# Performance work log

Hardware: AMD Instinct MI355X
Metric: run time of the kernel (lower is better)

## Reference

```python
import math
import jax
import jax.numpy as jnp
from jax import lax

D_MODEL = 1024
BATCH = 32
SEQ = 2048
DEPTH = 4

GRID_W = 64
CTX_LEN = 256
N_MIXERS = 4
EPS = 1e-6
ROPE_THETA = 10000.0
Q_BLOCK = 128
NEG_INF = -1e30

MLA_HEADS = 16
MLA_NOPE = 64
MLA_ROPE = 32
MLA_QK = MLA_NOPE + MLA_ROPE
MLA_V = 64
MLA_Q_LORA = 384
MLA_KV_LORA = 256

S5_GROUP = 16
S5_GROUPS = D_MODEL // S5_GROUP
S5_STATE = 64
S5_DT_MIN = 1e-3
S5_DT_MAX = 1e-1

NA_HEADS = 16
NA_HEAD_DIM = D_MODEL // NA_HEADS
NA_WIN_H = 8
NA_WIN_W = 16

GQA_HEADS = 8
GQA_KV_HEADS = 2
GQA_HEAD_DIM = D_MODEL // GQA_HEADS

FFN_HIDDEN = -(-(8 * D_MODEL) // (3 * 256)) * 256


def rmsnorm(x, g):
    xf = x.astype(jnp.float32)
    y = xf * lax.rsqrt(jnp.mean(xf * xf, axis=-1, keepdims=True) + EPS)
    return (y * g.astype(jnp.float32)).astype(x.dtype)


def modulate(x, g, shift, scale):
    return rmsnorm(x, g) * (1 + scale) + shift


def ada_terms(cvec, w, b):
    m = jax.nn.silu(cvec) @ w + b
    return jnp.split(m[..., None, :], 6, axis=-1)


def swiglu(h, w_in, w_out):
    a, b = jnp.split(h @ w_in, 2, axis=-1)
    return (jax.nn.silu(a) * b) @ w_out


def axial_rope_tables(n_tokens, rot_dim):
    t = jnp.arange(n_tokens, dtype=jnp.int32)
    axis_dim = rot_dim // 2
    inv_freq = ROPE_THETA ** (-jnp.arange(0, axis_dim, 2, dtype=jnp.float32) / axis_dim)

    def table(pos):
        ang = pos.astype(jnp.float32)[:, None] * inv_freq[None, :]
        return jnp.cos(ang), jnp.sin(ang)

    return table(t // GRID_W), table(t % GRID_W)


def rotate_pairs(x, cos, sin):
    d2 = x.shape[-1] // 2
    x1, x2 = x[..., :d2], x[..., d2:]
    c, s = cos[:, None, :], sin[:, None, :]
    return jnp.concatenate([x1 * c - x2 * s, x1 * s + x2 * c], axis=-1).astype(x.dtype)


def apply_axial_rope(x, tables):
    (cos_r, sin_r), (cos_c, sin_c) = tables
    half = x.shape[-1] // 2
    return jnp.concatenate([rotate_pairs(x[..., :half], cos_r, sin_r),
                            rotate_pairs(x[..., half:], cos_c, sin_c)], axis=-1)


def ctx_attention(q, k, v):
    B, C, H, dk = q.shape
    Hk = k.shape[2]
    qg = q.reshape(B, C, Hk, H // Hk, dk)
    s = jnp.einsum('bqkgd,bnkd->bkgqn', qg, k).astype(jnp.float32) * (dk ** -0.5)
    p = jax.nn.softmax(s, axis=-1).astype(v.dtype)
    o = jnp.einsum('bkgqn,bnkd->bqkgd', p, v)
    return o.reshape(B, C, H, v.shape[-1])


def latent_attention(q, kc, vc, kl, vl):
    B, S, H, dk = q.shape
    Hk = kl.shape[2]
    G = H // Hk
    dv = vl.shape[-1]
    k = jnp.concatenate([kc, kl], axis=1)
    v = jnp.concatenate([vc, vl], axis=1)
    nb = S // Q_BLOCK
    qb = q.reshape(B, nb, Q_BLOCK, Hk, G, dk).transpose(1, 0, 2, 3, 4, 5)
    scale = dk ** -0.5

    def one_block(qi):
        s = jnp.einsum('bqkgd,bnkd->bkgqn', qi, k).astype(jnp.float32) * scale
        p = jax.nn.softmax(s, axis=-1).astype(v.dtype)
        return jnp.einsum('bkgqn,bnkd->bqkgd', p, v)

    o = lax.map(one_block, qb)
    return o.transpose(1, 0, 2, 3, 4, 5).reshape(B, S, H, dv)


def qk_normed_qkv(h, w_qkv, n_q, n_kv, dh, g_qn, g_kn, tables, need_q):
    B, L, _ = h.shape
    q_cols = n_q * dh
    if need_q:
        z = h @ w_qkv
        q = rmsnorm(z[..., :q_cols].reshape(B, L, n_q, dh), g_qn)
        kv = z[..., q_cols:]
    else:
        q = None
        kv = h @ w_qkv[:, q_cols:]
    k = rmsnorm(kv[..., :n_kv * dh].reshape(B, L, n_kv, dh), g_kn)
    v = kv[..., n_kv * dh:].reshape(B, L, n_kv, dh)
    if tables is not None:
        k = apply_axial_rope(k, tables)
        if need_q:
            q = apply_axial_rope(q, tables)
    return q, k, v


def mla_queries(h, w_in, g_q, w_uq, g_qn, tables):
    B, L, _ = h.shape
    cq = rmsnorm(h @ w_in[:, :MLA_Q_LORA], g_q)
    q = rmsnorm((cq @ w_uq).reshape(B, L, MLA_HEADS, MLA_QK), g_qn)
    if tables is not None:
        q = jnp.concatenate([q[..., :MLA_NOPE], apply_axial_rope(q[..., MLA_NOPE:], tables)], axis=-1)
    return q


def mla_keys_values(h, w_in, g_kv, w_ukv, g_kn, tables):
    B, L, _ = h.shape
    z = h @ w_in[:, MLA_Q_LORA:]
    ckv = rmsnorm(z[..., :MLA_KV_LORA], g_kv)
    k_rope = jnp.broadcast_to(z[..., None, MLA_KV_LORA:], (B, L, MLA_HEADS, MLA_ROPE))
    kv = (ckv @ w_ukv).reshape(B, L, MLA_HEADS, MLA_NOPE + MLA_V)
    k = rmsnorm(jnp.concatenate([kv[..., :MLA_NOPE], k_rope], axis=-1), g_kn)
    if tables is not None:
        k = jnp.concatenate([k[..., :MLA_NOPE], apply_axial_rope(k[..., MLA_NOPE:], tables)], axis=-1)
    return k, kv[..., MLA_NOPE:]


def mla_mixer(hc, hl, w_in, g_q, g_kv, w_uq, w_ukv, g_qn, g_kn, w_o, tables, ctx_out):
    B, S, _ = hl.shape
    kc, vc = mla_keys_values(hc, w_in, g_kv, w_ukv, g_kn, None)
    kl, vl = mla_keys_values(hl, w_in, g_kv, w_ukv, g_kn, tables)
    ql = mla_queries(hl, w_in, g_q, w_uq, g_qn, tables)
    yl = latent_attention(ql, kc, vc, kl, vl).reshape(B, S, MLA_HEADS * MLA_V) @ w_o
    yc = None
    if ctx_out:
        qc = mla_queries(hc, w_in, g_q, w_uq, g_qn, None)
        yc = ctx_attention(qc, kc, vc).reshape(B, hc.shape[1], MLA_HEADS * MLA_V) @ w_o
    return yc, yl


def s5_discretise(a_re, a_im, log_dt, b_re, b_im):
    f32 = jnp.float32
    a_re, a_im = a_re.astype(f32), a_im.astype(f32)
    b_re, b_im = b_re.astype(f32), b_im.astype(f32)
    dt = jnp.exp(log_dt.astype(f32))[:, None]
    mag = jnp.exp(dt * a_re)
    ab_re = mag * jnp.cos(dt * a_im)
    ab_im = mag * jnp.sin(dt * a_im)
    den = a_re * a_re + a_im * a_im
    nr = ab_re - 1.0
    f_re = (nr * a_re + ab_im * a_im) / den
    f_im = (ab_im * a_re - nr * a_im) / den
    bb_re = f_re[..., None] * b_re - f_im[..., None] * b_im
    bb_im = f_re[..., None] * b_im + f_im[..., None] * b_re
    return ab_re, ab_im, bb_re, bb_im


def complex_affine_combine(e1, e2):
    a1r, a1i, b1r, b1i = e1
    a2r, a2i, b2r, b2i = e2
    return (a2r * a1r - a2i * a1i, a2r * a1i + a2i * a1r,
            a2r * b1r - a2i * b1i + b2r, a2r * b1i + a2i * b1r + b2i)


def s5_scan(ab_re, ab_im, bu_re, bu_im, reverse):
    L = bu_re.shape[1]
    a_re = jnp.broadcast_to(ab_re, (1, L) + ab_re.shape)
    a_im = jnp.broadcast_to(ab_im, (1, L) + ab_im.shape)
    _, _, h_re, h_im = lax.associative_scan(complex_affine_combine, (a_re, a_im, bu_re, bu_im),
                                            reverse=reverse, axis=1)
    return h_re, h_im


def s5_drive(u, bb_re, bb_im):
    return (jnp.einsum('blgc,gpc->blgp', u, bb_re), jnp.einsum('blgc,gpc->blgp', u, bb_im))


def s5_readout(h_re, h_im, c_re, c_im):
    return jnp.einsum('blgp,gcp->blgc', h_re, c_re) - jnp.einsum('blgp,gcp->blgc', h_im, c_im)


def s5_glu(y, w_glu):
    g = jax.nn.gelu(y)
    a, b = jnp.split(g @ w_glu, 2, axis=-1)
    return a * jax.nn.sigmoid(b)


def s5_mixer(hc, hl, a_re, a_im, log_dt, b_re, b_im, c_re, c_im, d_skip, w_glu, ctx_out):
    f32 = jnp.float32
    B, S, D = hl.shape
    C = hc.shape[1]
    uc = hc.astype(f32).reshape(B, C, S5_GROUPS, S5_GROUP)
    ul = hl.astype(f32).reshape(B, S, S5_GROUPS, S5_GROUP)
    yl = d_skip.astype(f32) * hl.astype(f32)
    yc = d_skip.astype(f32) * hc.astype(f32) if ctx_out else None
    for direction in range(2):
        reverse = direction == 1
        ab_re, ab_im, bb_re, bb_im = s5_discretise(a_re[direction], a_im[direction], log_dt[direction],
                                                   b_re[direction], b_im[direction])
        cr, ci = c_re[direction].astype(f32), c_im[direction].astype(f32)
        bc_re, bc_im = s5_drive(uc, bb_re, bb_im)
        sc_re, sc_im = s5_scan(ab_re, ab_im, bc_re, bc_im, reverse)
        edge_c = 0 if reverse else C - 1
        h0_re, h0_im = sc_re[:, edge_c], sc_im[:, edge_c]
        bl_re, bl_im = s5_drive(ul, bb_re, bb_im)
        edge_l = S - 1 if reverse else 0
        bl_re = bl_re.at[:, edge_l].add(ab_re * h0_re - ab_im * h0_im)
        bl_im = bl_im.at[:, edge_l].add(ab_re * h0_im + ab_im * h0_re)
        sl_re, sl_im = s5_scan(ab_re, ab_im, bl_re, bl_im, reverse)
        yl = yl + s5_readout(sl_re, sl_im, cr, ci).reshape(B, S, D)
        if ctx_out:
            yc = yc + s5_readout(sc_re, sc_im, cr, ci).reshape(B, C, D)
    out_l = s5_glu(yl.astype(hl.dtype), w_glu)
    out_c = s5_glu(yc.astype(hc.dtype), w_glu) if ctx_out else None
    return out_c, out_l


def na_mixer(hc, hl, w_qkv, g_qn, g_kn, rpb, w_o, ctx_out):
    B, S, _ = hl.shape
    rows = S // GRID_W
    kh = min(NA_WIN_H, rows)
    qc, kc, vc = qk_normed_qkv(hc, w_qkv, NA_HEADS, NA_HEADS, NA_HEAD_DIM, g_qn, g_kn, None, ctx_out)
    ql, kl, vl = qk_normed_qkv(hl, w_qkv, NA_HEADS, NA_HEADS, NA_HEAD_DIM, g_qn, g_kn, None, True)
    grid = (B, rows, GRID_W, NA_HEADS, NA_HEAD_DIM)
    q_grid, k_grid, v_grid = ql.reshape(grid), kl.reshape(grid), vl.reshape(grid)
    j = jnp.arange(GRID_W)
    col_start = jnp.clip(j - NA_WIN_W // 2, 0, GRID_W - NA_WIN_W)
    col_ok = (j[None, :] >= col_start[:, None]) & (j[None, :] < col_start[:, None] + NA_WIN_W)
    col_idx = jnp.clip(j[None, :] - j[:, None] + NA_WIN_W - 1, 0, 2 * NA_WIN_W - 2)
    key_ok = jnp.broadcast_to(col_ok[:, None, :], (GRID_W, kh, GRID_W)).reshape(GRID_W, kh * GRID_W)
# ... rest of the reference not shown
```

## Files before the change

### kernel.hip

```cpp
#include <hip/hip_runtime.h>
#include <hip/hip_cooperative_groups.h>
#include <cstdio>
#include <cstring>
namespace cg = cooperative_groups;

#define DI __device__ __forceinline__
#define LAS __attribute__((address_space(3)))
typedef unsigned short bf16_t;
typedef short bf16x8 __attribute__((ext_vector_type(8)));
typedef short s16x4 __attribute__((ext_vector_type(4)));
typedef float f32x4 __attribute__((ext_vector_type(4)));
typedef float f32x16 __attribute__((ext_vector_type(16)));
typedef unsigned u32x4 __attribute__((ext_vector_type(4)));
typedef unsigned u32x2 __attribute__((ext_vector_type(2)));
typedef __bf16 bf2_t __attribute__((ext_vector_type(2)));
typedef float f2_t __attribute__((ext_vector_type(2)));

constexpr int NB = 32, SEQ = 2048, CTXL = 256, TT = 2304, NR = NB * TT, DM = 1024, FH = 2816;
constexpr float EPS = 1e-6f, LOG2E = 1.4426950408889634f, L2_10000 = 13.287712379549449f;
constexpr int LDS_BYTES = 133120 + 64;

enum { I_X, I_C, I_CTX, I_CCTX, I_ADAW, I_ADAB, I_NMIX, I_NFFN, I_FWIN, I_FWOUT,
       I_MWIN, I_MGQ, I_MGKV, I_MWUQ, I_MWUKV, I_MGQN, I_MGKN, I_MWO,
       I_SARE, I_SAIM, I_SLDT, I_SBRE, I_SBIM, I_SCRE, I_SCIM, I_SD, I_SWGLU,
// ... 272 lines not shown
    pg8::Gemm g{A, Bt, NR, N, K, lda};
    pg8::gemm_phase<Epi>(lds, g, S, E);
}

struct WDesc { const float* src; bf16_t* dst; int K, N, Nout, half; const float* kscale; };
DI WDesc wdesc_of(const Params& p, int m) {
    unsigned char* ws = p.ws;
    if (m < 4) return WDesc{p.in[I_FWIN] + (size_t)m * 1024 * 5632, (bf16_t*)(ws + OFF_WFI + m * SZ_WFI), 1024, 5632, 5632, 2816, nullptr};
    if (m < 8) return WDesc{p.in[I_FWOUT] + (size_t)(m - 4) * 2816 * 1024, (bf16_t*)(ws + OFF_WFO + (m - 4) * SZ_WFO), 2816, 1024, 1024, 0, nullptr};
    switch (m) {
        case 8: return WDesc{p.in[I_MWIN], (bf16_t*)(ws + OFF_WMI), 1024, 672, 768, 0, nullptr};
        case 9: return WDesc{p.in[I_MWUQ], (bf16_t*)(ws + OFF_WUQ), 384, 1536, 1536, 0, p.in[I_MGQ]};
        case 10: return WDesc{p.in[I_MWUKV], (bf16_t*)(ws + OFF_WUKV), 256, 2048, 2048, 0, p.in[I_MGKV]};
        case 11: return WDesc{p.in[I_MWO], (bf16_t*)(ws + OFF_WMO), 1024, 1024, 1024, 0, nullptr};
        case 12: return WDesc{p.in[I_SWGLU], (bf16_t*)(ws + OFF_WGLU), 1024, 2048, 2048, 1024, nullptr};
        case 13: return WDesc{p.in[I_NWQKV], (bf16_t*)(ws + OFF_WNQ), 1024, 3072, 3072, 0, nullptr};
        case 14: return WDesc{p.in[I_NWO], (bf16_t*)(ws + OFF_WNO), 1024, 1024, 1024, 0, nullptr};
        case 15: return WDesc{p.in[I_GWQKV], (bf16_t*)(ws + OFF_WGQ), 1024, 1536, 1536, 0, nullptr};
        default: return WDesc{p.in[I_GWO], (bf16_t*)(ws + OFF_WGO), 1024, 1024, 1024, 0, nullptr};
    }
}
DI void prep_tile(LAS float* tile, const WDesc w, int tidx, int lane) {
    const int ntk = w.K / 64;
    const int kt = tidx % ntk, nt = tidx / ntk;
    const int n0 = nt * 64;
    int scol = n0;
    if (w.half) { const int t256 = n0 >> 8, ww = n0 & 255; scol = (ww >= 128 ? w.half : 0) + t256 * 128 + (ww & 127); }
    const int c4 = (lane & 15) * 4;
    f32x4 v[16];
#pragma unroll
    for (int i = 0; i < 16; ++i) {
        const int r = (lane >> 4) + 4 * i;
        v[i] = (f32x4){0.f, 0.f, 0.f, 0.f};
        if (scol + c4 < w.N) v[i] = *(const f32x4*)(w.src + (size_t)(kt * 64 + r) * w.N + scol + c4);
    }
#pragma unroll
    for (int i = 0; i < 16; ++i) {
        const int r = (lane >> 4) + 4 * i;
        f32x4 x = v[i];
        if (w.kscale) x *= w.kscale[kt * 64 + r];
#pragma unroll
        for (int j = 0; j < 4; ++j) tile[r * 65 + c4 + j] = x[j];
    }
    bf16_t* d = w.dst + (size_t)(n0 + lane) * w.K + kt * 64;
#pragma unroll
    for (int q = 0; q < 8; ++q) {
        float f[8];
#pragma unroll
        for (int k = 0; k < 8; ++k) f[k] = tile[(q * 8 + k) * 65 + lane];
        *(u32x4*)(d + q * 8) = pack8(f);
    }
}

DI void ada_item(const Params& p, float* ADA, int item, int lane) {
    const int layer = item / 192, n0 = (item - layer * 192) * 32;
    const int r = lane & 31, kh = lane >> 5;
    const float* W = p.in[I_ADAW] + (size_t)layer * 1024 * 6144 + n0 + r;
    const float* cb = p.in[I_C] + r * 1024 + kh * 8;
    const float* cc = p.in[I_CCTX] + kh * 8;
    f32x16 acc;
#pragma unroll
    for (int i = 0; i < 16; ++i) acc[i] = 0.f;
    float accc = 0.f;
    for (int k0 = 0; k0 < 1024; k0 += 32) {
        float wv[16], cv[16], xv[16];
#pragma unroll
        for (int h2 = 0; h2 < 2; ++h2) {
            const f32x4 c0 = *(const f32x4*)(cb + k0 + h2 * 16), c1 = *(const f32x4*)(cb + k0 + h2 * 16 + 4);
            const f32x4 x0 = *(const f32x4*)(cc + k0 + h2 * 16), x1 = *(const f32x4*)(cc + k0 + h2 * 16 + 4);
#pragma unroll
            for (int u = 0; u < 4; ++u) { cv[h2 * 8 + u] = c0[u]; cv[h2 * 8 + 4 + u] = c1[u]; xv[h2 * 8 + u] = x0[u]; xv[h2 * 8 + 4 + u] = x1[u]; }
#pragma unroll
            for (int u = 0; u < 8; ++u) wv[h2 * 8 + u] = W[(size_t)(k0 + h2 * 16 + kh * 8 + u) * 6144];
        }
#pragma unroll
        for (int u = 0; u < 16; ++u) {
            acc = __builtin_amdgcn_mfma_f32_32x32x2f32(silu_f(cv[u]), wv[u], acc, 0, 0, 0);
            accc += silu_f(xv[u]) * wv[u];
        }
    }
    accc += __shfl_xor(accc, 32);
    const float bias = p.in[I_ADAB][layer * 6144 + n0 + r];
#pragma unroll
    for (int i = 0; i < 16; ++i) {
        const int v = (i & 3) + 8 * (i >> 2) + 4 * kh;
        ADA[((size_t)layer * 33 + v) * 6144 + n0 + r] = acc[i] + bias;
    }
    if (kh == 0) ADA[((size_t)layer * 33 + 32) * 6144 + n0 + r] = accc + bias;
}

DI void phase0(LAS unsigned char* lds, const Params& p, float* ADA, unsigned* counter) {
    const int TIDX = otid();
    const int wave = __builtin_amdgcn_readfirstlane(TIDX >> 6), lane = TIDX & 63;
    LAS float* tile = (LAS float*)(lds + wave * 16640);
    constexpr int NADA = 4 * 192;
    for (;;) {
        int item = 0;
        if (lane == 0) item = (int)atomicAdd(counter, 1u);
        item = __builtin_amdgcn_readfirstlane(item);
        if (item < NADA) { ada_item(p, ADA, item, lane); continue; }
        int t = item - NADA, m = 0;
        bool found = false;
        for (m = 0; m < 17; ++m) {
            const WDesc w = wdesc_of(p, m);
            const int nt = (w.K / 64) * (w.Nout / 64);
            if (t < nt) { prep_tile(tile, w, t, lane); found = true; break; }
            t -= nt;
        }
        if (!found) break;
    }
}

DI void norm_phase(const float* lat_in, const float* ctx_in, float* lat_out, float* ctx_out, bool copy, const float* g,
                   const float* ada, int shidx, bf16_t* H, bool skipctx) {
    const int TIDX = otid(); const int BIDX = obid(); (void)TIDX; (void)BIDX;
    const int wave = TIDX >> 6, lane = TIDX & 63;
    for (int row = BIDX * 8 + wave; row < NR; row += gridDim.x * 8) {
        const int b = row / TT, t = row - b * TT;
        if (skipctx && t < CTXL) continue;
        const size_t ro = t < CTXL ? ((size_t)(b * CTXL + t) << 10) : ((size_t)(b * SEQ + t - CTXL) << 10);
        const float* src = (t < CTXL ? ctx_in : lat_in) + ro;
        const float* sh = ada + (size_t)(t < CTXL ? 32 : b) * 6144 + shidx * 1024;
        const float* sc = sh + 1024;
        f32x4 a[4];
        a[0] = *(const f32x4*)(src + lane * 8); a[1] = *(const f32x4*)(src + lane * 8 + 4);
        a[2] = *(const f32x4*)(src + 512 + lane * 8); a[3] = *(const f32x4*)(src + 512 + lane * 8 + 4);
        float ss = 0.f;
#pragma unroll
        for (int i = 0; i < 4; ++i)
#pragma unroll
            for (int j = 0; j < 4; ++j) ss += a[i][j] * a[i][j];
        ss = wsum(ss);
        const float r = rsqrtf(ss * (1.f / 1024.f) + EPS);
        if (copy) {
            float* dst = (t < CTXL ? ctx_out : lat_out) + ro;
            *(f32x4*)(dst + lane * 8) = a[0]; *(f32x4*)(dst + lane * 8 + 4) = a[1];
            *(f32x4*)(dst + 512 + lane * 8) = a[2]; *(f32x4*)(dst + 512 + lane * 8 + 4) = a[3];
        }
#pragma unroll
        for (int hf = 0; hf < 2; ++hf) {
            const int c0 = hf * 512 + lane * 8;
            float y[8];
#pragma unroll
            for (int q = 0; q < 2; ++q) {
                const f32x4 gv = *(const f32x4*)(g + c0 + q * 4), sv = *(const f32x4*)(sc + c0 + q * 4), hv = *(const f32x4*)(sh + c0 + q * 4);
#pragma unroll
                for (int j = 0; j < 4; ++j) y[q * 4 + j] = a[hf * 2 + q][j] * r * gv[j] * (1.f + sv[j]) + hv[j];
            }
            *(u32x4*)(H + ((size_t)row << 10) + c0) = pack8(y);
        }
    }
}

DI void mla_rope8(float* v, int sub, int s) {
    const float pos = (float)((sub < 2) ? (s >> 6) : (s & 63));
    const bool isx2 = sub & 1;
#pragma unroll
    for (int i = 0; i < 8; ++i) {
        const float other = __shfl_xor(v[i], 1);
        const float ang = pos * fexp2(-(float)i * (L2_10000 / 8.f));
        const float c = __cosf(ang), sn = __sinf(ang);
        v[i] = isx2 ? (other * sn + v[i] * c) : (v[i] * c - other * sn);
    }
}

DI void mla_r2(bf16_t* QB, bf16_t* KV, const bf16_t* Z, const float* gqn, const float* gkn) {
    const int TIDX = otid(); const int BIDX = obid(); (void)TIDX; (void)BIDX;
    const int wave = TIDX >> 6, lane = TIDX & 63, hd = lane >> 2, sub = lane & 3;
    for (int row = BIDX * 8 + wave; row < NR; row += gridDim.x * 8) {
        const int b = row / TT, t = row - b * TT; const bool latent = t >= CTXL; const int s = t - CTXL;
        const bf16_t* z = Z + (size_t)row * 768;
        bf16_t* qp = QB + (size_t)row * 1536 + hd * 96;
        bf16_t* kp = KV + (size_t)row * 2560 + hd * 160;
        unsigned zq[3];
#pragma unroll
        for (int i = 0; i < 3; ++i) zq[i] = *(const unsigned*)(z + lane * 6 + 2 * i);
        const u32x2 zk = *(const u32x2*)(z + 384 + lane * 4);
        const u32x4 q0 = *(const u32x4*)(qp + sub * 16), q1 = *(const u32x4*)(qp + sub * 16 + 8), q2 = *(const u32x4*)(qp + 64 + sub * 8);
        const u32x4 k0 = *(const u32x4*)(kp + sub * 16), k1 = *(const u32x4*)(kp + sub * 16 + 8);
        const u32x4 v0 = *(const u32x4*)(kp + 64 + sub * 16), v1 = *(const u32x4*)(kp + 64 + sub * 16 + 8);
        const u32x4 k2 = *(const u32x4*)(z + 640 + sub * 8);
        asm volatile("s_waitcnt vmcnt(0)" ::: "memory");
        float sq0 = 0.f, sk0 = 0.f;
#pragma unroll
        for (int i = 0; i < 3; ++i) { const float a0 = bf_lo(zq[i]), a1 = bf_hi(zq[i]); sq0 += a0 * a0 + a1 * a1; }
        { const float a0 = bf_lo(zk[0]), a1 = bf_hi(zk[0]), a2 = bf_lo(zk[1]), a3 = bf_hi(zk[1]); sk0 = a0 * a0 + a1 * a1 + a2 * a2 + a3 * a3; }
        sq0 = wsum(sq0); sk0 = wsum(sk0);
        const float rq0 = rsqrtf(sq0 * (1.f / 384.f) + EPS), rk0 = rsqrtf(sk0 * (1.f / 256.f) + EPS);
        float qn[16], qr[8], kn[16], kr[8], vv[16];
        unpack8(q0, qn); unpack8(q1, qn + 8); unpack8(q2, qr);
        unpack8(k0, kn); unpack8(k1, kn + 8); unpack8(k2, kr);
        unpack8(v0, vv); unpack8(v1, vv + 8);
#pragma unroll
        for (int i = 0; i < 16; ++i) { qn[i] *= rq0; kn[i] *= rk0; vv[i] *= rk0; }
#pragma unroll
        for (int i = 0; i < 8; ++i) qr[i] *= rq0;
        float sq = 0.f, sk = 0.f;
#pragma unroll
        for (int i = 0; i < 16; ++i) { sq += qn[i] * qn[i]; sk += kn[i] * kn[i]; }
#pragma unroll
        for (int i = 0; i < 8; ++i) { sq += qr[i] * qr[i]; sk += kr[i] * kr[i]; }
        sq += __shfl_xor(sq, 1); sq += __shfl_xor(sq, 2);
        sk += __shfl_xor(sk, 1); sk += __shfl_xor(sk, 2);
        const float rq = rsqrtf(sq * (1.f / 96.f) + EPS), rk = rsqrtf(sk * (1.f / 96.f) + EPS);
#pragma unroll
        for (int i = 0; i < 16; ++i) { qn[i] *= rq * gqn[sub * 16 + i]; kn[i] *= rk * gkn[sub * 16 + i]; }
#pragma unroll
        for (int i = 0; i < 8; ++i) { qr[i] *= rq * gqn[64 + sub * 8 + i]; kr[i] *= rk * gkn[64 + sub * 8 + i]; }
        if (latent) { mla_rope8(qr, sub, s); mla_rope8(kr, sub, s); }
        *(u32x4*)(qp + sub * 16) = pack8(qn); *(u32x4*)(qp + sub * 16 + 8) = pack8(qn + 8); *(u32x4*)(qp + 64 + sub * 8) = pack8(qr);
        *(u32x4*)(kp + sub * 16) = pack8(kn); *(u32x4*)(kp + sub * 16 + 8) = pack8(kn + 8); *(u32x4*)(kp + 64 + sub * 8) = pack8(kr);
        *(u32x4*)(kp + 96 + sub * 16) = pack8(vv); *(u32x4*)(kp + 96 + sub * 16 + 8) = pack8(vv + 8);
    }
}

template <int HD, int LPH, int ROPE>
DI void headnorm_phase(bf16_t* X, int stride, int nq, int koff, int nk, const float* gq, const float* gk) {
    const int TIDX = otid(); const int BIDX = obid(); (void)TIDX; (void)BIDX;
    const int wave = TIDX >> 6, lane = TIDX & 63, sub = lane % LPH, hl = lane / LPH;
    const int rstep = gridDim.x * 8;
    for (int row = BIDX * 8 + wave; row < NR; row += 2 * rstep) {
        u32x4 u[2][2][2];
#pragma unroll
        for (int rr = 0; rr < 2; ++rr)
#pragma unroll
            for (int pass = 0; pass < 2; ++pass) {
                const int r2 = row + rr * rstep;
                const bool act = (r2 < NR) && (hl < (pass ? nk : nq));
                const bf16_t* ptr = X + (size_t)r2 * stride + (pass ? koff : 0) + hl * HD + sub * 16;
                u[rr][pass][0] = (u32x4){0, 0, 0, 0}; u[rr][pass][1] = (u32x4){0, 0, 0, 0};
                if (act) { u[rr][pass][0] = *(const u32x4*)ptr; u[rr][pass][1] = *(const u32x4*)(ptr + 8); }
            }
        asm volatile("s_waitcnt vmcnt(0)" ::: "memory");
#pragma unroll
        for (int rr = 0; rr < 2; ++rr) {
            const int r2 = row + rr * rstep;
            const int b = r2 / TT, t = r2 - b * TT; const bool latent = t >= CTXL; const int s = t - CTXL;
#pragma unroll
            for (int pass = 0; pass < 2; ++pass) {
                const bool act = (r2 < NR) && (hl < (pass ? nk : nq));
                const float* g = pass ? gk : gq;
                bf16_t* ptr = X + (size_t)r2 * stride + (pass ? koff : 0) + hl * HD + sub * 16;
                float v[16]; unpack8(u[rr][pass][0], v); unpack8(u[rr][pass][1], v + 8);
                float ss = 0.f;
#pragma unroll
                for (int i = 0; i < 16; ++i) ss += v[i] * v[i];
#pragma unroll
                for (int o = 1; o < LPH; o <<= 1) ss += __shfl_xor(ss, o);
                const float rr_ = rsqrtf(ss * (1.f / HD) + EPS);
#pragma unroll
                for (int i = 0; i < 16; ++i) v[i] *= rr_ * g[sub * 16 + i];
                if (ROPE) {
                    if (latent) {
                        const int axis = sub >> 2; const bool isx2 = (sub >> 1) & 1;
                        const float pos = (float)(axis ? (s & 63) : (s >> 6));
#pragma unroll
                        for (int i = 0; i < 16; ++i) {
                            const float other = __shfl_xor(v[i], 2);
                            const int fi = (sub & 1) * 16 + i;
                            const float ang = pos * fexp2(-(float)fi * (L2_10000 / 32.f));
                            const float c = __cosf(ang), sn = __sinf(ang);
                            v[i] = isx2 ? (other * sn + v[i] * c) : (v[i] * c - other * sn);
                        }
                    }
                }
                if (act) { *(u32x4*)ptr = pack8(v); *(u32x4*)(ptr + 8) = pack8(v + 8); }
            }
        }
    }
}

struct AttnArgs { const bf16_t* Q; const bf16_t* K; const bf16_t* V; bf16_t* O; int qs, qh, ks, kh, vs, vh, nheads, gshift, ctx_out; const float* rpb; float sc; };

template <int DK, int DV, int NA>
DI void attn_phase(LAS unsigned char* lds, const AttnArgs a) {
    const int TIDX = otid(); const int BIDX = obid(); (void)TIDX; (void)BIDX;
    constexpr int KROW = DK * 2 + 16, VROW = DV * 2 + 16;
    constexpr int KBUF = 64 * KROW, VBUF = 64 * VROW;
    constexpr int OFFK = 0, OFFV = 2 * KBUF, OFFR = OFFV + 2 * VBUF;
    constexpr int KCH = DK / 8, VCH = DV / 8, NKC = 64 * KCH, NVC = 64 * VCH;
    constexpr int KPT = (NKC + 511) / 512, VPT = (NVC + 511) / 512;
    constexpr int NK0 = DK / 16, NQG = NK0 / 2;
    const int tid = TIDX, wave = __builtin_amdgcn_readfirstlane(tid >> 6), lane = tid & 63, r = lane & 31, hh = lane >> 5;
    const int i16 = lane & 15, tq = i16 >> 2, tp = i16 & 3, blk = (lane >> 4) & 1;
    const int nlat = NB * a.nheads * 8, ntot = nlat + (a.ctx_out ? NB * a.nheads : 0);
    LAS float* rpbL = (LAS float*)(lds + OFFR);
    for (int item = BIDX; item < ntot; item += gridDim.x) {
        int b, h, qb = 0; const bool isctx = item >= nlat;
        if (!isctx) { const int R = item >> 8, u = item & 255; const int qp = (R * 8 + (u & 7)) * 4 + (u >> 6); qb = (u >> 3) & 7; h = qp % a.nheads; b = qp / a.nheads; }
        else { const int bh = item - nlat; h = bh % a.nheads; b = bh / a.nheads; }
        const int hk = h >> a.gshift;
        const size_t rb = (size_t)b * TT;
        const bf16_t* Kb = a.K + hk * a.kh; const bf16_t* Vb = a.V + hk * a.vh;
        int ntiles = isctx ? 4 : 36, rlo = 0, wi = 0, wr0 = 0, c0 = 0;
        if (NA) {
            if (!isctx) { const int i0 = qb * 4; rlo = clampi(i0 - 4, 0, 24); const int rhi = clampi(i0 - 1, 0, 24) + 8; ntiles = 4 + rhi - rlo;
                wi = i0 + (wave >> 1); wr0 = clampi(wi - 4, 0, 24); c0 = (wave & 1) * 32; }
            if (tid < 465) rpbL[64 + tid] = a.rpb[h * 465 + tid] * LOG2E;
        }
        const size_t qrow = rb + (isctx ? 0 : 256 + qb * 256) + wave * 32 + r;
        bf16x8 qf[DK / 16];
#pragma unroll
        for (int k0 = 0; k0 < DK / 16; ++k0) qf[k0] = *(const bf16x8*)(a.Q + qrow * a.qs + h * a.qh + k0 * 16 + hh * 8);
        u32x4 kreg[KPT], vreg[VPT];
#define ATT_TILE_ROW(j) ((NA && (j) >= 4) ? rb + 256 + (size_t)(rlo + (j) - 4) * 64 : rb + (size_t)(j) * 64)
#define ATT_GLOADK(j) do { const size_t _tr = ATT_TILE_ROW(j); \
        _Pragma("unroll") for (int _i = 0; _i < KPT; ++_i) { const int _c = tid + _i * 512; if (_c < NKC) { const int _row = _c / KCH, _cc = _c - _row * KCH; kreg[_i] = *(const u32x4*)(Kb + (_tr + _row) * a.ks + _cc * 8); } } } while (0)
#define ATT_GLOADV(j) do { const size_t _tr = ATT_TILE_ROW(j); \
        _Pragma("unroll") for (int _i = 0; _i < VPT; ++_i) { const int _c = tid + _i * 512; if (_c < NVC) { const int _row = _c / VCH, _cc = _c - _row * VCH; vreg[_i] = *(const u32x4*)(Vb + (_tr + _row) * a.vs + _cc * 8); } } } while (0)
#define ATT_LSTOREK(buf) do { \
        _Pragma("unroll") for (int _i = 0; _i < KPT; ++_i) { const int _c = tid + _i * 512; if (_c < NKC) { const int _row = _c / KCH, _cc = _c - _row * KCH; *(LAS u32x4*)(lds + OFFK + (buf) * KBUF + _row * KROW + _cc * 16) = kreg[_i]; } } } while (0)
#define ATT_LSTOREV(buf) do { \
        _Pragma("unroll") for (int _i = 0; _i < VPT; ++_i) { const int _c = tid + _i * 512; if (_c < NVC) { const int _row = _c / VCH, _cc = _c - _row * VCH; *(LAS u32x4*)(lds + OFFV + (buf) * VBUF + _row * VROW + _cc * 16) = vreg[_i]; } } } while (0)
#define ATT_KFRAG(buf, idx) (*(const LAS bf16x8*)(lds + OFFK + (buf) * KBUF + (((idx) / NK0) * 32 + r) * KROW + ((idx) % NK0) * 32 + hh * 16))
#define ATT_QK(dst, buf) do { \
        _Pragma("unroll") for (int _x = 0; _x < 2 * NK0; ++_x) { const bf16x8 kf = ATT_KFRAG(buf, _x); \
            dst[_x / NK0] = __builtin_amdgcn_mfma_f32_32x32x16_bf16(kf, qf[_x % NK0], (_x % NK0) == 0 ? zero16 : dst[_x / NK0], 0, 0, 0); } } while (0)
#define ATT_ACTIVE(j) (!(NA && (j) >= 4) || ((rlo + (j) - 4 >= wr0) && (rlo + (j) - 4 < wr0 + 8)))
#define ATT_TILE(j, S, SN) do { \
        if ((j) + 2 < ntiles) ATT_GLOADK((j) + 2); \
        if ((j) + 1 < ntiles) ATT_GLOADV((j) + 1); \
        if (ATT_ACTIVE(j)) { \
            const int nb = ((j) + 1) & 1; \
            const LAS unsigned char* Vt = lds + OFFV + ((j) & 1) * VBUF; \
            bf16x8 kfr[2][NQG]; \
            _Pragma("unroll") for (int q = 0; q < NQG; ++q) kfr[0][q] = ATT_KFRAG(nb, q); \
            float mx = m_run; \
            if (NA && (j) >= 4) { \
                const int kr = rlo + (j) - 4; \
                const int ri = kr - wi + 7, qj = c0 + r, cs = clampi(qj - 8, 0, 48); \
                const LAS float* bp = rpbL + 64 + ri * 31 + (4 * hh - qj + 15); \
                const int vb = 4 * hh - cs; \
                _Pragma("unroll") for (int kb = 0; kb < 2; ++kb) \
                    _Pragma("unroll") for (int i = 0; i < 16; ++i) { \
                        const int ci = kb * 32 + (i & 3) + 8 * (i >> 2); \
                        const bool valid = (unsigned)(vb + ci) < 16u; \
                        const float x = valid ? __builtin_fmaf(S[kb][i], a.sc, bp[ci]) : -1e30f; \
                        S[kb][i] = x; mx = fmaxf(mx, x); } \
                mx = fmaxf(mx, __shfl_xor(mx, 32)); \
            } else { \
                float mr = -1e30f; \
                _Pragma("unroll") for (int kb = 0; kb < 2; ++kb) \
                    _Pragma("unroll") for (int i = 0; i < 16; ++i) mr = fmaxf(mr, S[kb][i]); \
                mr = fmaxf(mr, __shfl_xor(mr, 32)); \
                mx = fmaxf(mx, mr * a.sc); \
            } \
            if (__any(mx > m_run + 8.f)) {     \
                const float alpha = fexp2(m_run - mx); \
                lsum *= alpha; \
                _Pragma("unroll") for (int d = 0; d < DV / 32; ++d) \
                    _Pragma("unroll") for (int i = 0; i < 16; ++i) o[d][i] *= alpha; \
                m_run = mx; \
            } \
            mx = m_run; \
            __builtin_amdgcn_sched_barrier(0); \
            _Pragma("unroll") for (int grp = 0; grp < 4; ++grp) { \
                const int kb = grp >> 1, st = grp & 1; \
                if (grp < 3) { _Pragma("unroll") for (int q = 0; q < NQG; ++q) kfr[(grp + 1) & 1][q] = ATT_KFRAG(nb, (grp + 1) * NQG + q); } \
                bf16x8 vf[DV / 32]; \
                _Pragma("unroll") for (int d = 0; d < DV / 32; ++d) { \
                    const LAS unsigned char* ad = Vt + (kb * 32 + 16 * st + 4 * hh + tq) * VROW + (d * 32 + 16 * blk + 4 * tp) * 2; \
                    const s16x4 lo = __builtin_amdgcn_ds_read_tr16_b64_v4i16((LAS s16x4*)ad); \
                    const s16x4 hi = __builtin_amdgcn_ds_read_tr16_b64_v4i16((LAS s16x4*)(ad + 8 * VROW)); \
                    vf[d] = __builtin_shufflevector(lo, hi, 0, 1, 2, 3, 4, 5, 6, 7); } \
                _Pragma("unroll") for (int q = 0; q < NQG; ++q) { const int idx = grp * NQG + q; \
                    SN[idx / NK0] = __builtin_amdgcn_mfma_f32_32x32x16_bf16(kfr[grp & 1][q], qf[idx % NK0], (idx % NK0) == 0 ? zero16 : SN[idx / NK0], 0, 0, 0); } \
                __builtin_amdgcn_sched_barrier(0); \
                float pp[8]; \
                _Pragma("unroll") for (int i = 0; i < 8; ++i) { \
                    pp[i] = (NA && (j) >= 4) ? fexp2(S[kb][8 * st + i] - mx) : fexp2(__builtin_fmaf(S[kb][8 * st + i], a.sc, -mx)); lsum += pp[i]; } \
                const bf16x8 pf = __builtin_bit_cast(bf16x8, pack8(pp)); \
                __builtin_amdgcn_sched_barrier(0); \
                _Pragma("unroll") for (int d = 0; d < DV / 32; ++d) o[d] = __builtin_amdgcn_mfma_f32_32x32x16_bf16(vf[d], pf, o[d], 0, 0, 0); \
                __builtin_amdgcn_sched_barrier(0); \
            } \
        } else { \
            ATT_QK(SN, ((j) + 1) & 1); \
        } \
        if ((j) + 2 < ntiles) ATT_LSTOREK((j) & 1); \
        if ((j) + 1 < ntiles) ATT_LSTOREV(((j) + 1) & 1); \
        __syncthreads(); } while (0)
        ATT_GLOADK(0); ATT_GLOADV(0); ATT_LSTOREK(0); ATT_LSTOREV(0);
        ATT_GLOADK(1); ATT_LSTOREK(1);
        __syncthreads();
        f32x16 o[DV / 32];
#pragma unroll
        for (int d = 0; d < DV / 32; ++d)
#pragma unroll
            for (int i = 0; i < 16; ++i) o[d][i] = 0.f;
        f32x16 zero16;
#pragma unroll
        for (int i = 0; i < 16; ++i) zero16[i] = 0.f;
        float m_run = -1e30f, lsum = 0.f;
        f32x16 s[2], sn[2];
        ATT_QK(s, 0);
        __syncthreads();
        for (int j = 0; j < ntiles; j += 2) {
            ATT_TILE(j, s, sn);
            if (j + 1 < ntiles) ATT_TILE(j + 1, sn, s);
        }
        lsum += __shfl_xor(lsum, 32);
        const float inv = frcp(lsum);
        bf16_t* orow = a.O + (qrow << 10) + h * DV;
#pragma unroll
        for (int d = 0; d < DV / 32; ++d)
#pragma unroll
            for (int g = 0; g < 4; ++g)
                *(u32x2*)(orow + d * 32 + 8 * g + 4 * hh) = (u32x2){pk_bf16(o[d][4 * g] * inv, o[d][4 * g + 1] * inv), pk_bf16(o[d][4 * g + 2] * inv, o[d][4 * g + 3] * inv)};
#undef ATT_TILE_ROW
#undef ATT_GLOADK
#undef ATT_GLOADV
#undef ATT_LSTOREK
#undef ATT_LSTOREV
#undef ATT_KFRAG
#undef ATT_QK
#undef ATT_ACTIVE
#undef ATT_TILE
    }
}

DI void s5_scan_phase(LAS unsigned char* lds, const Params& p, bf16_t* H, bf16_t* YF) {
    const int TIDX = otid(); const int BIDX = obid(); (void)TIDX; (void)BIDX;
    const int wave = __builtin_amdgcn_readfirstlane(TIDX >> 6), lane = TIDX & 63;
    LAS float* BU = (LAS float*)(lds + wave * 12800);
    LAS bf16_t* Hh = (LAS bf16_t*)(lds + wave * 12800 + 8448);
    const int l15 = lane & 15, l4 = lane >> 4;
    for (int item = BIDX * 8 + wave; item < NB * 64; item += gridDim.x * 8) {
        const int g = item & 63, b = item >> 6;
        const float dsk = p.in[I_SD][g * 16 + l15];
        for (int dir = 0; dir < 2; ++dir) {
            const int pg = dir * 64 + g;
            const float dt = __expf(p.in[I_SLDT][pg]);
            const float* are = p.in[I_SARE] + pg * 64; const float* aim = p.in[I_SAIM] + pg * 64;
            float abr, abi;
            { const float ar = are[lane], ai = aim[lane]; const float mag = __expf(dt * ar); abr = mag * __cosf(dt * ai); abi = mag * __sinf(dt * ai); }
            bf16x8 bfr[8], cfr[4];
#pragma unroll
            for (int nt = 0; nt < 8; ++nt) {
                const int st = (nt & 3) * 16 + l15;
                const float ar = are[st], ai = aim[st]; const float mag = __expf(dt * ar);
                const float er = mag * __cosf(dt * ai), ei = mag * __sinf(dt * ai);
                const float den = ar * ar + ai * ai, nr = er - 1.f;
                const float fre = (nr * ar + ei * ai) / den, fim = (ei * ar - nr * ai) / den;
                float bb[8];
#pragma unroll
                for (int j = 0; j < 8; ++j) bb[j] = 0.f;
                if (lane < 32) {
                    const float* br = p.in[I_SBRE] + ((size_t)pg * 64 + st) * 16 + l4 * 8; const float* bi = p.in[I_SBIM] + ((size_t)pg * 64 + st) * 16 + l4 * 8;
#pragma unroll
                    for (int j = 0; j < 8; ++j) bb[j] = (nt < 4) ? (fre * br[j] - fim * bi[j]) : (fre * bi[j] + fim * br[j]);
                }
                bfr[nt] = __builtin_bit_cast(bf16x8, pack8(bb));
            }
#pragma unroll
            for (int kk = 0; kk < 4; ++kk) {
                const int k = (kk & 1) * 32 + l4 * 8;
                const float* cp = (kk < 2 ? p.in[I_SCRE] : p.in[I_SCIM]) + ((size_t)pg * 16 + l15) * 64 + k;
                float cc[8];
#pragma unroll
                for (int j = 0; j < 8; ++j) cc[j] = (kk < 2) ? cp[j] : -cp[j];
                cfr[kk] = __builtin_bit_cast(bf16x8, pack8(cc));
            }
            float hr = 0.f, hi = 0.f;
#define S5_TB(j) (dir ? ((j) < 16 ? 16 * (15 - (j)) : 256 + 16 * (143 - (j))) : 16 * (j))
            bf16x8 ufn = (bf16x8){0, 0, 0, 0, 0, 0, 0, 0};
            if (lane < 32) ufn = *(const bf16x8*)(H + (((size_t)b * TT + S5_TB(0) + l15) << 10) + g * 16 + l4 * 8);
            for (int j = 0; j < 144; ++j) {
                const int tb = S5_TB(j);
                const size_t row0 = (size_t)b * TT + tb;
                const bf16x8 uf = ufn;
                if (lane < 32 && j + 1 < 144) ufn = *(const bf16x8*)(H + (((size_t)b * TT + S5_TB(j + 1) + l15) << 10) + g * 16 + l4 * 8);
                float yfv[4], uv[4];
                if (dir) {
#pragma unroll
                    for (int i = 0; i < 4; ++i) {
                        const size_t o = ((row0 + l4 * 4 + i) << 10) + g * 16 + l15;
                        yfv[i] = __uint_as_float(((unsigned)YF[o]) << 16); uv[i] = __uint_as_float(((unsigned)H[o]) << 16);
                    }
                }
#pragma unroll
                for (int nt = 0; nt < 8; ++nt) {
                    const f32x4 acc = __builtin_amdgcn_mfma_f32_16x16x32_bf16(uf, bfr[nt], (f32x4){0.f, 0.f, 0.f, 0.f}, 0, 0, 0);
#pragma unroll
                    for (int i = 0; i < 4; ++i) BU[(l4 * 4 + i) * 132 + nt * 16 + l15] = acc[i];
                }
                float bur[16], bui[16];
#pragma unroll
                for (int tt = 0; tt < 16; ++tt) { bur[tt] = BU[tt * 132 + lane]; bui[tt] = BU[tt * 132 + 64 + lane]; }
                if (dir) {
#pragma unroll
                    for (int tt = 15; tt >= 0; --tt) {
                        const float nhr = abr * hr - abi * hi + bur[tt], nhi = abr * hi + abi * hr + bui[tt];
                        hr = nhr; hi = nhi;
                        const unsigned pr = pk_bf16(hr, hi);
                        Hh[tt * 136 + lane] = (bf16_t)(pr & 0xffffu); Hh[tt * 136 + 64 + lane] = (bf16_t)(pr >> 16);
                    }
                } else {
#pragma unroll
                    for (int tt = 0; tt < 16; ++tt) {
                        const float nhr = abr * hr - abi * hi + bur[tt], nhi = abr * hi + abi * hr + bui[tt];
                        hr = nhr; hi = nhi;
                        const unsigned pr = pk_bf16(hr, hi);
                        Hh[tt * 136 + lane] = (bf16_t)(pr & 0xffffu); Hh[tt * 136 + 64 + lane] = (bf16_t)(pr >> 16);
                    }
                }
                f32x4 ya = (f32x4){0.f, 0.f, 0.f, 0.f};
#pragma unroll
                for (int kk = 0; kk < 4; ++kk) {
                    const bf16x8 af = *(const LAS bf16x8*)(Hh + l15 * 136 + kk * 32 + l4 * 8);
                    ya = __builtin_amdgcn_mfma_f32_16x16x32_bf16(af, cfr[kk], ya, 0, 0, 0);
                }
                if (dir == 0) {
#pragma unroll
                    for (int i = 0; i < 4; ++i) YF[((row0 + l4 * 4 + i) << 10) + g * 16 + l15] = (bf16_t)(pk_bf16(ya[i], 0.f) & 0xffffu);
                } else {
#pragma unroll
                    for (int i = 0; i < 4; ++i) {
                        const size_t o = ((row0 + l4 * 4 + i) << 10) + g * 16 + l15;
                        const float y = gelu_tanh(dsk * uv[i] + yfv[i] + ya[i]);
                        H[o] = (bf16_t)(pk_bf16(y, 0.f) & 0xffffu);
                    }
                }
            }
        }
    }
}

#define XB_TMO      128
#define XB_XCNT(j)  (256  + 64 * (j))
#define XB_XSUB(j)  (1280 + 64 * (j))
#define XB_XGEN(j)  (2304 + 64 * (j))
#define XB_TOP      3328
#define XB_TOPGEN   3392
#define XCD_BAR_WORDS 3456
#define XB_SPIN_CAP (1u << 18)
DI unsigned xb_ld(unsigned* p)              { return __hip_atomic_load(p, __ATOMIC_RELAXED, __HIP_MEMORY_SCOPE_AGENT); }
DI unsigned xb_add(unsigned* p, unsigned v) { return __hip_atomic_fetch_add(p, v, __ATOMIC_RELAXED, __HIP_MEMORY_SCOPE_AGENT); }
DI unsigned xb_xcc_id() { return (unsigned)__builtin_amdgcn_s_getreg((3 << 11) | 20) & 0xFu; }
#define XB_SPIN(cond, bar) do { unsigned _sp = 0; while (cond) { __builtin_amdgcn_s_sleep(1); \
    if ((++_sp & 255u) == 0u) { if (xb_ld(&(bar)[XB_TMO])) break; if (_sp > XB_SPIN_CAP) { atomicAdd(&(bar)[XB_TMO], 1u); break; } } } } while (0)
struct XcdBarrier { unsigned* bar; unsigned x; volatile LAS unsigned* st; };
DI XcdBarrier xcd_barrier_post(unsigned* bar, volatile LAS unsigned* st) {
    XcdBarrier b; b.bar = bar; b.x = xb_xcc_id(); b.st = st;
    if (threadIdx.x == 0) (void)xb_add(&bar[XB_XCNT(b.x)], 1u);
    return b;
}
DI void xcd_barrier_complete(unsigned* bar, unsigned x, unsigned& nloc, unsigned& nx) {
    const unsigned G = gridDim.x * gridDim.y * gridDim.z;
    unsigned sum, cnt, mine, sp = 0u;
    for (;;) {
        sum = 0u; cnt = 0u; mine = 0u;
#pragma unroll
        for (unsigned j = 0; j < 16; ++j) { const unsigned c = xb_ld(&bar[XB_XCNT(j)]); sum += c; cnt += (c > 0u) ? 1u : 0u; mine = (j == x) ? c : mine; }
        if (sum == G) break;
        __builtin_amdgcn_s_sleep(1);
        if ((++sp & 255u) == 0u) { if (xb_ld(&bar[XB_TMO])) break; if (sp > XB_SPIN_CAP) { atomicAdd(&bar[XB_TMO], 1u); break; } }
    }
    nloc = mine > 0u ? mine : 1u; nx = cnt > 0u ? cnt : 1u;
}
DI void xcd_barrier(const XcdBarrier& b) {
    asm volatile("s_waitcnt vmcnt(0)" ::: "memory");
    __syncthreads();
    if (threadIdx.x == 0) {
        unsigned* bar = b.bar;
        __builtin_amdgcn_s_waitcnt(0);
        unsigned nloc = b.st[0], nx = b.st[1];
        if (nloc == 0u) { xcd_barrier_complete(bar, b.x, nloc, nx); b.st[0] = nloc; b.st[1] = nx; }
        const unsigned old = xb_add(&bar[XB_XSUB(b.x)], 1u);
        const unsigned gen = old / nloc;
        if (old + 1u == (gen + 1u) * nloc) {
            __builtin_amdgcn_fence(__ATOMIC_RELEASE, "agent");
            asm volatile("s_waitcnt vmcnt(0)" ::: "memory");
            const unsigned og = xb_add(&bar[XB_TOP], 1u);
            const unsigned tg = og / nx;
            if (og + 1u == (tg + 1u) * nx) xb_add(&bar[XB_TOPGEN], 1u);
            else XB_SPIN(xb_ld(&bar[XB_TOPGEN]) == tg, bar);
            __builtin_amdgcn_fence(__ATOMIC_ACQUIRE, "agent");
            xb_add(&bar[XB_XGEN(b.x)], 1u);
            asm volatile("s_waitcnt vmcnt(0)" ::: "memory");
        } else {
            XB_SPIN(xb_ld(&bar[XB_XGEN(b.x)]) == gen, bar);
            __builtin_amdgcn_fence(__ATOMIC_ACQUIRE, "agent");
            asm volatile("s_waitcnt vmcnt(0)" ::: "memory");
        }
    }
    __syncthreads();
}

__global__ void __launch_bounds__(512, 2) mega(const Params p) {
    extern __shared__ __attribute__((aligned(16))) unsigned char shm[];
    LAS unsigned char* lds = (LAS unsigned char*)shm;
    cg::grid_group grid = cg::this_grid();
    LAS unsigned* xbst = (LAS unsigned*)(lds + 133120);
    if (threadIdx.x < 4) xbst[threadIdx.x] = 0u;
    __syncthreads();
    const XcdBarrier xb = xcd_barrier_post((unsigned*)(p.ws + OFF_BAR), (volatile LAS unsigned*)xbst);
    unsigned char* ws = p.ws;
    float* ADA = (float*)(ws + OFF_ADA);
    float* XC = (float*)(ws + OFF_XC);
    bf16_t* HB = (bf16_t*)(ws + OFF_HB);
    float* LAT = p.out;
    int pid = 0;
#define PH_BEGIN if (pid >= p.ph_lo && pid < p.ph_hi) {
#define PH_END if (pid + 1 < p.ph_hi) { if (pid == 0) grid.sync(); else xcd_barrier(xb); } } ++pid;

    PH_BEGIN
    {
        phase0(lds, p, ADA, (unsigned*)(ws + OFF_BAR + 14336));
    }
    PH_END

    for (int layer = 0; layer < 4; ++layer) {
        const float* ada = ADA + (size_t)layer * 33 * 6144;
        const int last = layer == 3;
        PH_BEGIN
        norm_phase(layer == 0 ? p.in[I_X] : LAT, layer == 0 ? p.in[I_CTX] : XC, LAT, XC, false, p.in[I_NMIX] + layer * 1024, ada, 0, HB, false);
        PH_END
        if (layer == 0) {
            bf16_t* Z = (bf16_t*)(ws + OFF_Z); bf16_t* KV = (bf16_t*)(ws + OFF_KV); bf16_t* QB = (bf16_t*)(ws + OFF_QB);
            PH_BEGIN
            run_gemm(lds, HB, 1024, (const bf16_t*)(ws + OFF_WMI), 768, 1024, 0, pg8::EpiStore{Z, 768, 0});
            PH_END
            PH_BEGIN
            run_gemm(lds, Z, 768, (const bf16_t*)(ws + OFF_WUQ), 1536, 384, 0, pg8::EpiStore{QB, 1536, 0});
            run_gemm(lds, Z + 384, 768, (const bf16_t*)(ws + OFF_WUKV), 2048, 256, 0, pg8::EpiStore{KV, 2560, 1});
            PH_END
            PH_BEGIN
            mla_r2(QB, KV, Z, p.in[I_MGQN], p.in[I_MGKN]);
            PH_END
            PH_BEGIN
            attn_phase<96, 64, 0>(lds, AttnArgs{QB, KV, KV + 96, HB, 1536, 96, 2560, 160, 2560, 160, 16, 0, 1, nullptr, 0.10206207261596575f * LOG2E});
            PH_END
            PH_BEGIN
            run_gemm(lds, HB, 1024, (const bf16_t*)(ws + OFF_WMO), 1024, 1024, 0, pg8::EpiRes{LAT, XC, ada, 2, p.in[I_X], p.in[I_CTX]});
            PH_END
        } else if (layer == 1) {
            bf16_t* YF = (bf16_t*)(ws + OFF_BIG);
            PH_BEGIN
            s5_scan_phase(lds, p, HB, YF);
            PH_END
            PH_BEGIN
            run_gemm(lds, HB, 1024, (const bf16_t*)(ws + OFF_WGLU), 2048, 1024, 0, pg8::EpiGluRes{LAT, XC, ada, 2});
            PH_END
        } else if (layer == 2) {
            bf16_t* QKV = (bf16_t*)(ws + OFF_BIG);
            PH_BEGIN
            run_gemm(lds, HB, 1024, (const bf16_t*)(ws + OFF_WNQ), 3072, 1024, 0, pg8::EpiStore{QKV, 3072, 0});
            PH_END
            PH_BEGIN
            headnorm_phase<64, 4, 0>(QKV, 3072, 16, 1024, 16, p.in[I_NGQN], p.in[I_NGKN]);
            PH_END
            PH_BEGIN
            attn_phase<64, 64, 1>(lds, AttnArgs{QKV, QKV + 1024, QKV + 2048, HB, 3072, 64, 3072, 64, 3072, 64, 16, 0, 1, p.in[I_NRPB], 0.125f * LOG2E});
            PH_END
            PH_BEGIN
            run_gemm(lds, HB, 1024, (const bf16_t*)(ws + OFF_WNO), 1024, 1024, 0, pg8::EpiRes{LAT, XC, ada, 2, LAT, XC});
            PH_END
        } else {
            bf16_t* QKV = (bf16_t*)(ws + OFF_BIG);
            PH_BEGIN
            run_gemm(lds, HB, 1024, (const bf16_t*)(ws + OFF_WGQ), 1536, 1024, 0, pg8::EpiStore{QKV, 1536, 0});
            PH_END
            PH_BEGIN
            headnorm_phase<128, 8, 1>(QKV, 1536, 8, 1024, 2, p.in[I_GGQN], p.in[I_GGKN]);
            PH_END
            PH_BEGIN
            attn_phase<128, 128, 0>(lds, AttnArgs{QKV, QKV + 1024, QKV + 1280, HB, 1536, 128, 1536, 128, 1536, 128, 8, 2, 0, nullptr, 0.08838834764831845f * LOG2E});
            PH_END
            PH_BEGIN
            run_gemm(lds, HB, 1024, (const bf16_t*)(ws + OFF_WGO), 1024, 1024, 1, pg8::EpiRes{LAT, XC, ada, 2, LAT, XC});
            PH_END
        }
        bf16_t* ACT = (bf16_t*)(ws + OFF_BIG);
        PH_BEGIN
        norm_phase(LAT, XC, LAT, XC, false, p.in[I_NFFN] + layer * 1024, ada, 3, HB, last);
        PH_END
        PH_BEGIN
        run_gemm(lds, HB, 1024, (const bf16_t*)(ws + OFF_WFI + layer * SZ_WFI), 5632, 1024, last, pg8::EpiSwiglu{ACT, FH});
        PH_END
        PH_BEGIN
        run_gemm(lds, ACT, 2816, (const bf16_t*)(ws + OFF_WFO + layer * SZ_WFO), 1024, 2816, last, pg8::EpiRes{LAT, XC, ada, 5, LAT, XC});
        PH_END
    }
}

extern "C" void kernel_launch(void* const* d_in, const int* in_sizes, int n_in, void* d_out, int out_size, void* d_ws, size_t ws_size, hipStream_t stream) {
    static int grid_blocks = 0;
    if (!grid_blocks) {
        hipFuncSetAttribute((const void*)mega, hipFuncAttributeMaxDynamicSharedMemorySize, LDS_BYTES);
        int dev = 0, cus = 0, per_cu = 0;
        hipGetDevice(&dev);
        hipDeviceGetAttribute(&cus, hipDeviceAttributeMultiprocessorCount, dev);
        hipOccupancyMaxActiveBlocksPerMultiprocessor(&per_cu, mega, 512, LDS_BYTES);
        if (per_cu < 1) per_cu = 1;
        grid_blocks = cus * 1;
    }
    if (ws_size < WS_NEED) fprintf(stderr, "workspace too small: %zu < %zu\n", ws_size, (size_t)WS_NEED);
    Params p; memset(&p, 0, sizeof(p));
    for (int i = 0; i < N_IN; ++i) p.in[i] = (const float*)d_in[i];
    p.out = (float*)d_out; p.ws = (unsigned char*)d_ws; p.ph_lo = 0; p.ph_hi = 1000;
    hipMemsetAsync((unsigned char*)d_ws + OFF_BAR, 0, 16384, stream);
    void* args[] = {&p};
    hipError_t e = hipLaunchCooperativeKernel((const void*)mega, dim3(grid_blocks), dim3(512), args, LDS_BYTES, stream);
    if (e != hipSuccess) fprintf(stderr, "cooperative launch failed: %s (grid %d)\n", hipGetErrorString(e), grid_blocks);
}
```

Measured before the change: 12.09 ms.

## Share K/V staging registers in attention and vectorize S5 scan LDS traffic

The attention tile loop now uses one register staging buffer for both K and V prefetch. The V tile is stored to LDS and the next K tile is loaded midway through the PV loop, which lowers register pressure and moves global loads to a different point in the pipeline. The S5 scan switches its BU scratch to a transposed, padded layout so it can use 128-bit LDS stores and loads. It also interleaves the real and imaginary hidden-state halves as packed 32-bit writes, with the C-matrix fragment built to match that interleaving. The trade-off is a shorter prefetch distance for K and more LDS per wave in the scan.

```diff
diff --git a/kernel.hip b/kernel.hip
--- a/kernel.hip
+++ b/kernel.hip
@@ -598,23 +598,22 @@
         bf16x8 qf[DK / 16];
 #pragma unroll
         for (int k0 = 0; k0 < DK / 16; ++k0) qf[k0] = *(const bf16x8*)(a.Q + qrow * a.qs + h * a.qh + k0 * 16 + hh * 8);
-        u32x4 kreg[KPT], vreg[VPT];
+        u32x4 sreg[KPT > VPT ? KPT : VPT];
 #define ATT_TILE_ROW(j) ((NA && (j) >= 4) ? rb + 256 + (size_t)(rlo + (j) - 4) * 64 : rb + (size_t)(j) * 64)
 #define ATT_GLOADK(j) do { const size_t _tr = ATT_TILE_ROW(j); \
-        _Pragma("unroll") for (int _i = 0; _i < KPT; ++_i) { const int _c = tid + _i * 512; if (_c < NKC) { const int _row = _c / KCH, _cc = _c - _row * KCH; kreg[_i] = *(const u32x4*)(Kb + (_tr + _row) * a.ks + _cc * 8); } } } while (0)
+        _Pragma("unroll") for (int _i = 0; _i < KPT; ++_i) { const int _c = tid + _i * 512; if (_c < NKC) { const int _row = _c / KCH, _cc = _c - _row * KCH; sreg[_i] = *(const u32x4*)(Kb + (_tr + _row) * a.ks + _cc * 8); } } } while (0)
 #define ATT_GLOADV(j) do { const size_t _tr = ATT_TILE_ROW(j); \
-        _Pragma("unroll") for (int _i = 0; _i < VPT; ++_i) { const int _c = tid + _i * 512; if (_c < NVC) { const int _row = _c / VCH, _cc = _c - _row * VCH; vreg[_i] = *(const u32x4*)(Vb + (_tr + _row) * a.vs + _cc * 8); } } } while (0)
+        _Pragma("unroll") for (int _i = 0; _i < VPT; ++_i) { const int _c = tid + _i * 512; if (_c < NVC) { const int _row = _c / VCH, _cc = _c - _row * VCH; sreg[_i] = *(const u32x4*)(Vb + (_tr + _row) * a.vs + _cc * 8); } } } while (0)
 #define ATT_LSTOREK(buf) do { \
-        _Pragma("unroll") for (int _i = 0; _i < KPT; ++_i) { const int _c = tid + _i * 512; if (_c < NKC) { const int _row = _c / KCH, _cc = _c - _row * KCH; *(LAS u32x4*)(lds + OFFK + (buf) * KBUF + _row * KROW + _cc * 16) = kreg[_i]; } } } while (0)
+        _Pragma("unroll") for (int _i = 0; _i < KPT; ++_i) { const int _c = tid + _i * 512; if (_c < NKC) { const int _row = _c / KCH, _cc = _c - _row * KCH; *(LAS u32x4*)(lds + OFFK + (buf) * KBUF + _row * KROW + _cc * 16) = sreg[_i]; } } } while (0)
 #define ATT_LSTOREV(buf) do { \
-        _Pragma("unroll") for (int _i = 0; _i < VPT; ++_i) { const int _c = tid + _i * 512; if (_c < NVC) { const int _row = _c / VCH, _cc = _c - _row * VCH; *(LAS u32x4*)(lds + OFFV + (buf) * VBUF + _row * VROW + _cc * 16) = vreg[_i]; } } } while (0)
+        _Pragma("unroll") for (int _i = 0; _i < VPT; ++_i) { const int _c = tid + _i * 512; if (_c < NVC) { const int _row = _c / VCH, _cc = _c - _row * VCH; *(LAS u32x4*)(lds + OFFV + (buf) * VBUF + _row * VROW + _cc * 16) = sreg[_i]; } } } while (0)
 #define ATT_KFRAG(buf, idx) (*(const LAS bf16x8*)(lds + OFFK + (buf) * KBUF + (((idx) / NK0) * 32 + r) * KROW + ((idx) % NK0) * 32 + hh * 16))
 #define ATT_QK(dst, buf) do { \
         _Pragma("unroll") for (int _x = 0; _x < 2 * NK0; ++_x) { const bf16x8 kf = ATT_KFRAG(buf, _x); \
             dst[_x / NK0] = __builtin_amdgcn_mfma_f32_32x32x16_bf16(kf, qf[_x % NK0], (_x % NK0) == 0 ? zero16 : dst[_x / NK0], 0, 0, 0); } } while (0)
 #define ATT_ACTIVE(j) (!(NA && (j) >= 4) || ((rlo + (j) - 4 >= wr0) && (rlo + (j) - 4 < wr0 + 8)))
 #define ATT_TILE(j, S, SN) do { \
-        if ((j) + 2 < ntiles) ATT_GLOADK((j) + 2); \
         if ((j) + 1 < ntiles) ATT_GLOADV((j) + 1); \
         if (ATT_ACTIVE(j)) { \
             const int nb = ((j) + 1) & 1; \
@@ -669,14 +668,20 @@
                 __builtin_amdgcn_sched_barrier(0); \
                 _Pragma("unroll") for (int d = 0; d < DV / 32; ++d) o[d] = __builtin_amdgcn_mfma_f32_32x32x16_bf16(vf[d], pf, o[d], 0, 0, 0); \
                 __builtin_amdgcn_sched_barrier(0); \
+                if (grp == 1) { \
+                    if ((j) + 1 < ntiles) ATT_LSTOREV(((j) + 1) & 1); \
+                    if ((j) + 2 < ntiles) ATT_GLOADK((j) + 2); \
+                    __builtin_amdgcn_sched_barrier(0); \
+                } \
             } \
         } else { \
             ATT_QK(SN, ((j) + 1) & 1); \
+            if ((j) + 1 < ntiles) ATT_LSTOREV(((j) + 1) & 1); \
+            if ((j) + 2 < ntiles) ATT_GLOADK((j) + 2); \
         } \
         if ((j) + 2 < ntiles) ATT_LSTOREK((j) & 1); \
-        if ((j) + 1 < ntiles) ATT_LSTOREV(((j) + 1) & 1); \
         __syncthreads(); } while (0)
-        ATT_GLOADK(0); ATT_GLOADV(0); ATT_LSTOREK(0); ATT_LSTOREV(0);
+        ATT_GLOADK(0); ATT_LSTOREK(0); ATT_GLOADV(0); ATT_LSTOREV(0);
         ATT_GLOADK(1); ATT_LSTOREK(1);
         __syncthreads();
         f32x16 o[DV / 32];
@@ -718,8 +723,8 @@
 DI void s5_scan_phase(LAS unsigned char* lds, const Params& p, bf16_t* H, bf16_t* YF) {
     const int TIDX = otid(); const int BIDX = obid(); (void)TIDX; (void)BIDX;
     const int wave = __builtin_amdgcn_readfirstlane(TIDX >> 6), lane = TIDX & 63;
-    LAS float* BU = (LAS float*)(lds + wave * 12800);
-    LAS bf16_t* Hh = (LAS bf16_t*)(lds + wave * 12800 + 8448);
+    LAS float* BU = (LAS float*)(lds + wave * 14592);
+    LAS bf16_t* Hh = (LAS bf16_t*)(lds + wave * 14592 + 10240);
     const int l15 = lane & 15, l4 = lane >> 4;
     for (int item = BIDX * 8 + wave; item < NB * 64; item += gridDim.x * 8) {
         const int g = item & 63, b = item >> 6;
@@ -750,11 +755,12 @@
             }
 #pragma unroll
             for (int kk = 0; kk < 4; ++kk) {
-                const int k = (kk & 1) * 32 + l4 * 8;
-                const float* cp = (kk < 2 ? p.in[I_SCRE] : p.in[I_SCIM]) + ((size_t)pg * 16 + l15) * 64 + k;
+                const int st0 = kk * 16 + l4 * 4;
+                const f32x4 cr4 = *(const f32x4*)(p.in[I_SCRE] + ((size_t)pg * 16 + l15) * 64 + st0);
+                const f32x4 ci4 = *(const f32x4*)(p.in[I_SCIM] + ((size_t)pg * 16 + l15) * 64 + st0);
                 float cc[8];
 #pragma unroll
-                for (int j = 0; j < 8; ++j) cc[j] = (kk < 2) ? cp[j] : -cp[j];
+                for (int j = 0; j < 4; ++j) { cc[2 * j] = cr4[j]; cc[2 * j + 1] = -ci4[j]; }
                 cfr[kk] = __builtin_bit_cast(bf16x8, pack8(cc));
             }
             float hr = 0.f, hi = 0.f;
@@ -777,27 +783,28 @@
 #pragma unroll
                 for (int nt = 0; nt < 8; ++nt) {
                     const f32x4 acc = __builtin_amdgcn_mfma_f32_16x16x32_bf16(uf, bfr[nt], (f32x4){0.f, 0.f, 0.f, 0.f}, 0, 0, 0);
-#pragma unroll
-                    for (int i = 0; i < 4; ++i) BU[(l4 * 4 + i) * 132 + nt * 16 + l15] = acc[i];
+                    *(LAS f32x4*)(BU + (nt * 16 + l15) * 20 + l4 * 4) = acc;
                 }
                 float bur[16], bui[16];
 #pragma unroll
-                for (int tt = 0; tt < 16; ++tt) { bur[tt] = BU[tt * 132 + lane]; bui[tt] = BU[tt * 132 + 64 + lane]; }
+                for (int q = 0; q < 4; ++q) {
+                    const f32x4 r4 = *(const LAS f32x4*)(BU + lane * 20 + q * 4), i4 = *(const LAS f32x4*)(BU + (64 + lane) * 20 + q * 4);
+#pragma unroll
+                    for (int e = 0; e < 4; ++e) { bur[q * 4 + e] = r4[e]; bui[q * 4 + e] = i4[e]; }
+                }
                 if (dir) {
 #pragma unroll
                     for (int tt = 15; tt >= 0; --tt) {
                         const float nhr = abr * hr - abi * hi + bur[tt], nhi = abr * hi + abi * hr + bui[tt];
                         hr = nhr; hi = nhi;
-                        const unsigned pr = pk_bf16(hr, hi);
-                        Hh[tt * 136 + lane] = (bf16_t)(pr & 0xffffu); Hh[tt * 136 + 64 + lane] = (bf16_t)(pr >> 16);
+                        *(LAS unsigned*)(Hh + tt * 136 + 2 * lane) = pk_bf16(hr, hi);
                     }
                 } else {
 #pragma unroll
                     for (int tt = 0; tt < 16; ++tt) {
                         const float nhr = abr * hr - abi * hi + bur[tt], nhi = abr * hi + abi * hr + bui[tt];
                         hr = nhr; hi = nhi;
-                        const unsigned pr = pk_bf16(hr, hi);
-                        Hh[tt * 136 + lane] = (bf16_t)(pr & 0xffffu); Hh[tt * 136 + 64 + lane] = (bf16_t)(pr >> 16);
+                        *(LAS unsigned*)(Hh + tt * 136 + 2 * lane) = pk_bf16(hr, hi);
                     }
                 }
                 f32x4 ya = (f32x4){0.f, 0.f, 0.f, 0.f};
```

Measured after the change: 12.02 ms. About the same (-0.5%).
